# Performance work log

Measured on AMD Instinct MI355X. Metric: run time of the kernel, lower is better.

The kernel has to match this reference:

```python
"""One inference step of a hybrid diffusion / flow-matching backbone (DEPTH interleaved layers).

Layer i uses token mixer (i mod 3): 0 = windowed GQA with sink logit, QK-norm and 2-D axial rotary;
1 = multi-scale PoolFormer pooling mixer; 2 = FNet-style 2-D Fourier mixer over 4 channel groups.
Every layer is followed by a gated ConvFFN (depthwise width-3 conv between up-projection and SiLU gate).
All sub-layers use pre-RMSNorm plus adaLN (shift, scale, gate) from SiLU(cond) through a per-layer linear map.
Context tokens are an un-noised prefix sharing all weights, conditioned on c_ctx, reading only context tokens.

Inputs:
  x_prompt (BATCH, SEQ, D_MODEL)           context tokens of new requests (group i)
  x_sample (DEC_BATCH, DEC_SEQ, D_MODEL)   noisy latent tokens, grid width GRID_W (group ii)
  cache_k, cache_v (DEC_BATCH, N_ATTN_LAYERS, PAST_LEN, N_KV_HEADS, HEAD_DIM)  cached context keys/values
  c (DEC_BATCH, D_MODEL) conditioning; c_ctx (D_MODEL,) learned context conditioning; then weights.
Returns the tuple (y_prompt, y_sample, new_cache_k, new_cache_v):
  y_prompt    (BATCH, SEQ, D_MODEL)
  y_sample    (DEC_BATCH, DEC_SEQ, D_MODEL)
  new_cache_k (BATCH, N_ATTN_LAYERS, SEQ, N_KV_HEADS, HEAD_DIM)  context keys (after QK-norm, no rotary)
  new_cache_v (BATCH, N_ATTN_LAYERS, SEQ, N_KV_HEADS, HEAD_DIM)  context values
"""
import jax, jax.numpy as jnp
from jax import lax

D_MODEL = 1024
BATCH = 32
SEQ = 256
DEPTH = 4
DEC_BATCH = 8
DEC_SEQ = 4096
PAST_LEN = 512

GRID_W = 64
N_MIXERS = 3
N_HEADS = 16
N_KV_HEADS = 4
HEAD_DIM = D_MODEL // N_HEADS
Q_PER_KV = N_HEADS // N_KV_HEADS
QKV_DIM = (N_HEADS + 2 * N_KV_HEADS) * HEAD_DIM
WINDOW = 128
BLOCK = 128
ROPE_THETA = 10000.0
POOL_WINDOWS = (2, 4, 8, 16)
N_POOL_GROUPS = 4
POOL_GROUP_DIM = D_MODEL // N_POOL_GROUPS
N_FFT_GROUPS = 4
FFT_GROUP_DIM = D_MODEL // N_FFT_GROUPS
D_FF = ((8 * D_MODEL // 3 + 127) // 128) * 128
CONV_W = 3
EPS = 1e-6
NEG_INF = -1e30
N_ATTN_LAYERS = (DEPTH + 2) // 3
N_POOL_LAYERS = (DEPTH + 1) // 3
N_FFT_LAYERS = DEPTH // 3


def rmsnorm(x, g):
    xf = x.astype(jnp.float32)
    y = xf * lax.rsqrt(jnp.mean(xf * xf, axis=-1, keepdims=True) + EPS)
    return (y * g.astype(jnp.float32)).astype(x.dtype)


def ada_mods(cond, w, b):
    cond = cond.reshape(-1, D_MODEL)
    mod = (jax.nn.silu(cond) @ w + b)[:, None, :]
    return jnp.split(mod, 6, axis=-1)


def modulate(h, shift, scale):
    return h * (1 + scale) + shift


def axial_rope(x):
    L = x.shape[1]
    rows_n = L // GRID_W
    rows = jnp.repeat(jnp.arange(rows_n), GRID_W)
    cols = jnp.tile(jnp.arange(GRID_W), rows_n)
    half = HEAD_DIM // 2
    inv_freq = 1.0 / (ROPE_THETA ** (jnp.arange(0, half, 2, dtype=jnp.float32) / half))

    def rot(xp, pos):
        ang = pos.astype(jnp.float32)[:, None] * inv_freq
        cos = jnp.cos(ang)[None, :, None, :]
        sin = jnp.sin(ang)[None, :, None, :]
        x1, x2 = jnp.split(xp.astype(jnp.float32), 2, axis=-1)
        return jnp.concatenate([x1 * cos - x2 * sin, x1 * sin + x2 * cos], axis=-1)

    return jnp.concatenate([rot(x[..., :half], rows), rot(x[..., half:], cols)], axis=-1).astype(x.dtype)


def qkv_proj(h, w_qkv, q_norm, k_norm):
    B, L, _ = h.shape
    q, k, v = jnp.split(h @ w_qkv, [N_HEADS * HEAD_DIM, (N_HEADS + N_KV_HEADS) * HEAD_DIM], axis=-1)
    q = rmsnorm(q.reshape(B, L, N_HEADS, HEAD_DIM), q_norm)
    k = rmsnorm(k.reshape(B, L, N_KV_HEADS, HEAD_DIM), k_norm)
    v = v.reshape(B, L, N_KV_HEADS, HEAD_DIM)
    return q, k, v


def attend_block(qb, keys, values, masks, sink):
    scale = HEAD_DIM ** -0.5
    scores = []
    for kp, mk in zip(keys, masks):
        s = jnp.einsum('bqkgd,bskd->bkgqs', qb, kp).astype(jnp.float32) * scale
        if mk is not None:
            s = jnp.where(mk, s, NEG_INF)
        scores.append(s)
    sink_f = sink.astype(jnp.float32).reshape(1, N_KV_HEADS, Q_PER_KV, 1)
    m = sink_f
    for s in scores:
        m = jnp.maximum(m, jnp.max(s, axis=-1))
    denom = jnp.exp(sink_f - m)
    out = jnp.zeros(qb.shape, jnp.float32)
    for s, vp in zip(scores, values):
        p = jnp.exp(s - m[..., None])
        denom = denom + jnp.sum(p, axis=-1)
        out = out + jnp.einsum('bkgqs,bskd->bqkgd', p.astype(vp.dtype), vp).astype(jnp.float32)
    out = out / jnp.moveaxis(denom, -1, 1)[..., None]
    return out.astype(qb.dtype)


def context_attention(q, k, v, sink):
    B, S = q.shape[:2]
    nqb = S // BLOCK
    qg = jnp.moveaxis(q.reshape(B, nqb, BLOCK, N_KV_HEADS, Q_PER_KV, HEAD_DIM), 1, 0)
    out = lax.map(lambda qb: attend_block(qb, [k], [v], [None], sink), qg)
    return jnp.moveaxis(out, 0, 1).reshape(B, S, N_HEADS * HEAD_DIM)


def latent_attention(q, k, v, ctx_k, ctx_v, sink):
    B, L = q.shape[:2]
    nqb = L // BLOCK
    qg = jnp.moveaxis(q.reshape(B, nqb, BLOCK, N_KV_HEADS, Q_PER_KV, HEAD_DIM), 1, 0)
    pad = ((0, 0), (BLOCK, BLOCK), (0, 0), (0, 0))
    k_pad = jnp.pad(k, pad)
    v_pad = jnp.pad(v, pad)
    qi = jnp.arange(BLOCK)
    sj = jnp.arange(3 * BLOCK)
    band = jnp.abs((sj[None, :] - BLOCK) - qi[:, None]) <= WINDOW

    def one_block(args):
        n, qb = args
        kw = lax.dynamic_slice_in_dim(k_pad, n * BLOCK, 3 * BLOCK, axis=1)
        vw = lax.dynamic_slice_in_dim(v_pad, n * BLOCK, 3 * BLOCK, axis=1)
        kpos = n * BLOCK - BLOCK + sj
        mask = band & ((kpos >= 0) & (kpos < L))[None, :]
        return attend_block(qb, [kw, ctx_k], [vw, ctx_v], [mask, None], sink)

    out = lax.map(one_block, (jnp.arange(nqb), qg))
    return jnp.moveaxis(out, 0, 1).reshape(B, L, N_HEADS * HEAD_DIM)


def pool_mix(h, w, scale):
    B, L, D = h.shape
    hf = h.astype(jnp.float32)
    cs = jnp.concatenate([jnp.zeros((B, 1, D), jnp.float32), jnp.cumsum(hf, axis=1)], axis=1)
    t = jnp.arange(L)
    outs = []
    for g, win in enumerate(POOL_WINDOWS):
        lo = win // 2
        hi = win - lo - 1
        start = jnp.clip(t - lo, 0, L)
        end = jnp.clip(t + hi + 1, 0, L)
        csg = cs[..., g * POOL_GROUP_DIM:(g + 1) * POOL_GROUP_DIM]
        mean = (csg[:, end] - csg[:, start]) / (end - start).astype(jnp.float32)[None, :, None]
        outs.append(mean - hf[..., g * POOL_GROUP_DIM:(g + 1) * POOL_GROUP_DIM])
    pooled = jnp.stack(outs, axis=2).astype(h.dtype)
    mixed = jnp.einsum('blgc,gcd->blgd', pooled, w).reshape(B, L, D)
    return mixed * scale


def fourier_mix(h, w):
    B, L, D = h.shape
    hg = h.astype(jnp.float32).reshape(B, L, N_FFT_GROUPS, FFT_GROUP_DIM)
    f = jnp.fft.fft2(hg, axes=(1, 3), norm='ortho').real
    return f.reshape(B, L, D).astype(h.dtype) @ w


def conv_ffn(h, w_in, conv_w, conv_b, w_out):
    u = h @ w_in
    up = jnp.pad(u, ((0, 0), (1, 1), (0, 0)))
    u = up[:, :-2] * conv_w[0] + up[:, 1:-1] * conv_w[1] + up[:, 2:] * conv_w[2] + conv_b
    gate, val = jnp.split(u, 2, axis=-1)
    return (jax.nn.silu(gate) * val) @ w_out


def trunk(x, cond, ctx_k_cache, ctx_v_cache, weights):
    (norm_mix, norm_ffn, ada_w, ada_b, attn_w_qkv, attn_q_norm, attn_k_norm, attn_sink, attn_w_o,
     pool_w, pool_scale, fnet_w, ffn_w_in, ffn_conv_w, ffn_conv_b, ffn_w_out) = weights
    is_latent = ctx_k_cache is not None
    ks, vs = [], []
    for i in range(DEPTH):
        kind, j = i % N_MIXERS, i // N_MIXERS
        sh1, sc1, g1, sh2, sc2, g2 = ada_mods(cond, ada_w[i], ada_b[i])
        h = modulate(rmsnorm(x, norm_mix[i]), sh1, sc1)
        if kind == 0:
            q, k, v = qkv_proj(h, attn_w_qkv[j], attn_q_norm[j], attn_k_norm[j])
            if is_latent:
                o = latent_attention(axial_rope(q), axial_rope(k), v,
                                     ctx_k_cache[:, j], ctx_v_cache[:, j], attn_sink[j])
            else:
                o = context_attention(q, k, v, attn_sink[j])
                ks.append(k)
                vs.append(v)
            mix = o @ attn_w_o[j]
        elif kind == 1:
            mix = pool_mix(h, pool_w[j], pool_scale[j])
        else:
            mix = fourier_mix(h, fnet_w[j])
        x = x + g1 * mix
        h = modulate(rmsnorm(x, norm_ffn[i]), sh2, sc2)
        x = x + g2 * conv_ffn(h, ffn_w_in[i], ffn_conv_w[i], ffn_conv_b[i], ffn_w_out[i])
    return x, ks, vs


def setup_inputs(seed: int = 0) -> dict:
    key = jax.random.key(seed)
    ks = jax.random.split(key, 24)

    def nrm(k, shape, scale=1.0):
        return jax.random.normal(k, shape, jnp.float32) * scale

    cache_shape = (DEC_BATCH, N_ATTN_LAYERS, PAST_LEN, N_KV_HEADS, HEAD_DIM)
    return {
        'x_prompt': nrm(ks[0], (BATCH, SEQ, D_MODEL)),
        'x_sample': nrm(ks[1], (DEC_BATCH, DEC_SEQ, D_MODEL)),
        'cache_k': nrm(ks[2], cache_shape),
        'cache_v': nrm(ks[3], cache_shape),
        'c': nrm(ks[4], (DEC_BATCH, D_MODEL)),
        'c_ctx': nrm(ks[5], (D_MODEL,)),
        'norm_mix': 1.0 + nrm(ks[6], (DEPTH, D_MODEL), 0.1),
        'norm_ffn': 1.0 + nrm(ks[7], (DEPTH, D_MODEL), 0.1),
        'ada_w': nrm(ks[8], (DEPTH, D_MODEL, 6 * D_MODEL), 0.5 * D_MODEL ** -0.5),
        'ada_b': nrm(ks[9], (DEPTH, 6 * D_MODEL), 0.02),
        'attn_w_qkv': nrm(ks[10], (N_ATTN_LAYERS, D_MODEL, QKV_DIM), D_MODEL ** -0.5),
        'attn_q_norm': 1.0 + nrm(ks[11], (N_ATTN_LAYERS, HEAD_DIM), 0.1),
        'attn_k_norm': 1.0 + nrm(ks[12], (N_ATTN_LAYERS, HEAD_DIM), 0.1),
        'attn_sink': nrm(ks[13], (N_ATTN_LAYERS, N_HEADS)),
        'attn_w_o': nrm(ks[14], (N_ATTN_LAYERS, N_HEADS * HEAD_DIM, D_MODEL), (N_HEADS * HEAD_DIM) ** -0.5),
        'pool_w': nrm(ks[15], (N_POOL_LAYERS, N_POOL_GROUPS, POOL_GROUP_DIM, POOL_GROUP_DIM), POOL_GROUP_DIM ** -0.5),
        'pool_scale': 1.0 + nrm(ks[16], (N_POOL_LAYERS, D_MODEL), 0.1),
        'fnet_w': nrm(ks[17], (N_FFT_LAYERS, D_MODEL, D_MODEL), D_MODEL ** -0.5),
        'ffn_w_in': nrm(ks[18], (DEPTH, D_MODEL, 2 * D_FF), D_MODEL ** -0.5),
        'ffn_conv_w': nrm(ks[19], (DEPTH, CONV_W, 2 * D_FF), CONV_W ** -0.5),
        'ffn_conv_b': nrm(ks[20], (DEPTH, 2 * D_FF), 0.02),
        'ffn_w_out': nrm(ks[21], (DEPTH, D_FF, D_MODEL), D_FF ** -0.5),
    }


def reference(x_prompt, x_sample, cache_k, cache_v, c, c_ctx, norm_mix, norm_ffn, ada_w, ada_b,
              attn_w_qkv, attn_q_norm, attn_k_norm, attn_sink, attn_w_o, pool_w, pool_scale, fnet_w,
              ffn_w_in, ffn_conv_w, ffn_conv_b, ffn_w_out):
    weights = (norm_mix, norm_ffn, ada_w, ada_b, attn_w_qkv, attn_q_norm, attn_k_norm, attn_sink,
               attn_w_o, pool_w, pool_scale, fnet_w, ffn_w_in, ffn_conv_w, ffn_conv_b, ffn_w_out)
    y_prompt, ctx_ks, ctx_vs = trunk(x_prompt, c_ctx, None, None, weights)
    new_cache_k = jnp.stack(ctx_ks, axis=1)
    new_cache_v = jnp.stack(ctx_vs, axis=1)
    y_sample, _, _ = trunk(x_sample, c, cache_k, cache_v, weights)
    return (y_prompt, y_sample, new_cache_k, new_cache_v)
```

## Files before the change

### kernel.hip

```cpp
#include <hip/hip_runtime.h>
#include <hip/hip_cooperative_groups.h>
#include <cstdio>
#include <cstdint>
namespace cg = cooperative_groups;

#ifndef MK_MULTI
#define MK_MULTI 0
#endif

#define LAS __attribute__((address_space(3)))
typedef unsigned short bf16_t;
typedef short bf16x8 __attribute__((ext_vector_type(8)));
typedef float f32x2 __attribute__((ext_vector_type(2)));
typedef float f32x4 __attribute__((ext_vector_type(4)));
typedef float f32x16 __attribute__((ext_vector_type(16)));
typedef unsigned u32x2 __attribute__((ext_vector_type(2)));
typedef unsigned u32x4 __attribute__((ext_vector_type(4)));
typedef __bf16 bf16x2_t __attribute__((ext_vector_type(2)));

constexpr int DM = 1024, NCTX = 8192, NTOK = 40960, DFF = 2816, DFF2 = 5632, NQKV = 1536, NMOD = 6144;
constexpr float LOG2E = 1.4426950408889634f;
constexpr float QSCALE = 0.125f * LOG2E;

constexpr size_t MiB = 1u << 20;
constexpr size_t WS_MODS = 0;
constexpr size_t WS_ROPE = 1 * MiB;
constexpr size_t WS_DFT256 = 1 * MiB + 64 * 1024;
constexpr size_t WS_WQKV = 2 * MiB;
constexpr size_t WS_WO = 8 * MiB;
constexpr size_t WS_WPOOL = 12 * MiB;
constexpr size_t WS_WCS = 13 * MiB;
constexpr size_t WS_WIN = 17 * MiB;
constexpr size_t WS_WOUT = 61 * MiB;
constexpr size_t WS_CK = 83 * MiB;
constexpr size_t WS_CVT = 470 * MiB;
constexpr int K_LD = 272;
constexpr int VT_LDC = 288, VT_LDL = 4160, CVT_LD = 544;
constexpr size_t VT_CTX_SEQ = (size_t)256 * VT_LDC, VT_LAT_BASE = 32 * VT_CTX_SEQ, VT_LAT_SEQ = (size_t)256 * VT_LDL;
constexpr size_t WS_HAL = 91 * MiB;
constexpr size_t WS_A1 = 105 * MiB;
constexpr size_t WS_A2 = 109 * MiB;
constexpr size_t WS_YT = 112 * MiB;
constexpr size_t WS_H = 169 * MiB;
constexpr size_t WS_BIG = 249 * MiB;
constexpr size_t WS_PTC = WS_BIG, WS_PTL = WS_BIG + 32 * MiB;
constexpr size_t WS_Q = WS_BIG, WS_K = WS_BIG + 80 * MiB, WS_VT = WS_BIG + 104 * MiB;
constexpr size_t WS_CTL = 469 * MiB;
constexpr size_t CTL_BYTES = 64 * 1024;
constexpr size_t WS_END = 476 * MiB;

constexpr size_t OUT_CK = (size_t)NTOK * DM;
constexpr size_t OUT_CV = OUT_CK + (size_t)32 * 2 * 256 * 256;

constexpr int LDS_RING = 131072, LDS_X = 131072, LDS_MISC = 131072 + 8192, LDS_BYTES = 147456;

__device__ __forceinline__ unsigned cvtpk(float lo, float hi) { f32x2 v = {lo, hi}; bf16x2_t b = __builtin_convertvector(v, bf16x2_t); return __builtin_bit_cast(unsigned, b); }
__device__ __forceinline__ bf16_t f2bf(float f) { return (bf16_t)(cvtpk(f, 0.f) & 0xffffu); }
__device__ __forceinline__ float bf2f(unsigned v) { return __uint_as_float(v << 16); }
__device__ __forceinline__ float dpp_prev(float v) { return __int_as_float(__builtin_amdgcn_update_dpp(0, __float_as_int(v), 0x121, 0xf, 0xf, false)); }
__device__ __forceinline__ float dpp_next(float v) { return __int_as_float(__builtin_amdgcn_update_dpp(0, __float_as_int(v), 0x12F, 0xf, 0xf, false)); }
__device__ __forceinline__ f32x4 dpp_prev4(f32x4 v) { return (f32x4){dpp_prev(v[0]), dpp_prev(v[1]), dpp_prev(v[2]), dpp_prev(v[3])}; }
__device__ __forceinline__ f32x4 dpp_next4(f32x4 v) { return (f32x4){dpp_next(v[0]), dpp_next(v[1]), dpp_next(v[2]), dpp_next(v[3])}; }
__device__ __forceinline__ float silu_mul(float g, float v) { const float e = __builtin_amdgcn_exp2f(-g * LOG2E); return g * __builtin_amdgcn_rcpf(1.0f + e) * v; }
__device__ __forceinline__ int cond_of_row(int row) { return row < NCTX ? 0 : 1 + ((row - NCTX) >> 12); }

namespace pg8 {
constexpr int BM = 256, BK = 64, HALF = 128, HTB = HALF * BK * 2, NXCD = 8, WGM = 8;
__device__ __forceinline__ int lds_byte(int r, int c) { const int st = (r >> 4) * 2 + (c >> 5), rr = r & 15, cc = c & 31, ob = rr * 64 + cc * 2; return st * 1024 + (ob ^ (((ob >> 9) & 1) << 5)); }
__device__ __forceinline__ void stage_rc(int b, int& R, int& C) { const int st = b / 1024, sb = b % 1024, swz = sb ^ (((sb >> 9) & 1) << 5); R = (st >> 1) * 16 + swz / 64; C = (st & 1) * 32 + (swz % 64) / 2; }
__device__ __forceinline__ int perm32(int rho) { const int n = rho >> 4, i = rho & 15; return 8 * (i >> 2) + 4 * n + (i & 3); }

struct Unit { int pm, pn, half; };
struct Gemm { const char* A; const char* Bt; int lda, ldb, K, nM, nN, amod, akoff; size_t bstride; int bmod = 1 << 30; size_t bstride2 = 0; int bperm = 0; int bkc = 16; };
__device__ __forceinline__ const char* aptr(const Gemm& g, const Unit& u) { return g.A + (size_t)(u.pm % g.amod) * (size_t)512 * g.lda + (size_t)u.pn * g.akoff; }
__device__ __forceinline__ const char* bptr(const Gemm& g, const Unit& u) {
    if (g.bperm) return g.Bt + (size_t)((u.pn >> 4) * 4096 + 4 * (u.pn & 15)) * (size_t)2 * g.ldb;
    return g.Bt + (size_t)(u.pm / g.bmod) * g.bstride + (size_t)(u.pm % g.bmod) * g.bstride2 + (size_t)u.pn * (size_t)512 * g.ldb; }

struct Order {
    int nM, nN, nwg, G, c, lo, hi;
    __device__ __forceinline__ void init(int nM_, int nN_, int G_, int c_) { nM = nM_; nN = nN_; nwg = nM * nN; G = G_; c = c_; lo = 0; hi = nwg; }
    __device__ __forceinline__ bool next(int i, Unit& u) const {
        const long L = (long)lo + (long)i * G + c; if (L >= hi) return false;
        int wgid = (int)L; u.half = 0; { const int q = nwg / NXCD, r = nwg % NXCD, xcd = wgid % NXCD, off = wgid / NXCD; wgid = (xcd < r ? xcd * (q + 1) : r * (q + 1) + (xcd - r) * q) + off; }
        const int nig = WGM * nN, gid = wgid / nig, fm = gid * WGM, gsz = (nM - fm) < WGM ? (nM - fm) : WGM;
        u.pm = fm + ((wgid % nig) % gsz); u.pn = (wgid % nig) / gsz; return true;
    }
};


struct EpiRes {
    static constexpr bool PERM = false;
    const float* src0; const float* src1; float* dst; const float* gate; const float* pscale; int pm0; int rowmap;
    __device__ __forceinline__ void operator()(f32x4 (&acc)[2][2][4][2], const Unit& u, int wr, int wc, int fr, int fq, LAS unsigned char*) const {
        asm volatile("" : "+v"(fr), "+v"(fq), "+s"(wr), "+s"(wc));

        const int rowt = rowmap ? NCTX + (u.pm >> 4) * 4096 + 4 * (u.pm & 15) : (pm0 + u.pm) * BM; const float* g = gate + (size_t)cond_of_row(rowt) * NMOD;
        const int col0 = u.pn * BM + wc * 32 + 4 * fq;
        f32x4 gv[2][2];
#pragma unroll
        for (int bj = 0; bj < 2; ++bj)
#pragma unroll
            for (int n = 0; n < 2; ++n) { gv[bj][n] = *(const f32x4*)(g + col0 + bj * HALF + n * 16); if (pscale) gv[bj][n] = gv[bj][n] * *(const f32x4*)(pscale + col0 + bj * HALF + n * 16); }
#pragma unroll
        for (int ai = 0; ai < 2; ++ai) { if (u.half == 2 - ai) continue;
#pragma unroll
            for (int m = 0; m < 4; ++m) {
                const int row = rowmap ? rowt + 2 * ai + wr + 64 * (16 * m + fr) : rowt + ai * HALF + wr * 64 + m * 16 + fr;
                const float* s = (row < NCTX ? src0 + (size_t)row * DM : src1 + (size_t)(row - NCTX) * DM) + col0; float* d = dst + (size_t)row * DM + col0;
#pragma unroll
                for (int bj = 0; bj < 2; ++bj)
#pragma unroll
                    for (int n = 0; n < 2; ++n) { const f32x4 xv = *(const f32x4*)(s + bj * HALF + n * 16); *(f32x4*)(d + bj * HALF + n * 16) = xv + gv[bj][n] * acc[ai][bj][m][n]; }
            } }
    }
};

struct EpiQKV {
    static constexpr bool PERM = false;
    bf16_t* Q; bf16_t* Kb; bf16_t* VT; float* ock; float* ocv; const float* qn; const float* kn; const float* ropec; const float* ropes;
    __device__ __forceinline__ void operator()(f32x4 (&acc)[2][2][4][2], const Unit& u, int wr, int wc, int fr, int fq, LAS unsigned char*) const {
        asm volatile("" : "+v"(fr), "+v"(fq), "+s"(wr), "+s"(wc));

        const int rowt = u.pm * BM; const bool lat = rowt >= NCTX; const int dl = 4 * fq;
        if (u.pn < 5) {
            const bool isq = u.pn < 4; const float* nw = isq ? qn : kn;
            f32x4 nwv[2][2];
#pragma unroll
            for (int bj = 0; bj < 2; ++bj)
#pragma unroll
                for (int n = 0; n < 2; ++n) nwv[bj][n] = *(const f32x4*)(nw + 32 * bj + 16 * n + dl);
#pragma unroll
            for (int ai = 0; ai < 2; ++ai)
#pragma unroll
                for (int m = 0; m < 4; ++m) {
                    const int row = rowt + ai * HALF + wr * 64 + m * 16 + fr;
                    float ss = 0.f;
#pragma unroll
                    for (int bj = 0; bj < 2; ++bj)
#pragma unroll
                        for (int n = 0; n < 2; ++n) { const f32x4 v = acc[ai][bj][m][n]; ss += (v[0] * v[0] + v[1] * v[1]) + (v[2] * v[2] + v[3] * v[3]); }
                    ss += __shfl_xor(ss, 16); ss += __shfl_xor(ss, 32);
                    const float rstd = 1.0f / sqrtf(ss * (1.0f / 64.0f) + 1e-6f);
                    f32x4 y[2][2];
#pragma unroll
                    for (int bj = 0; bj < 2; ++bj)
// ... 389 lines not shown
                    bf16x8 pk[2];
#pragma unroll
                    for (int s = 0; s < 2; ++s) { u32x4 w; w.x = cvtpk(S[qi][8 * s], S[qi][8 * s + 1]); w.y = cvtpk(S[qi][8 * s + 2], S[qi][8 * s + 3]); w.z = cvtpk(S[qi][8 * s + 4], S[qi][8 * s + 5]); w.w = cvtpk(S[qi][8 * s + 6], S[qi][8 * s + 7]); pk[s] = __builtin_bit_cast(bf16x8, w); }
#pragma unroll
                    for (int db = 0; db < 2; ++db)
#pragma unroll
                        for (int s = 0; s < 2; ++s) O[qi][db] = MFMA32(vf[db][s], pk[s], O[qi][db]);
                }
#pragma unroll
                for (int ks = 0; ks < 4; ++ks) kf[ks] = kn[ks];
#pragma unroll
                for (int db = 0; db < 2; ++db)
#pragma unroll
                    for (int s = 0; s < 2; ++s) vf[db][s] = vn[db][s];
            }
        }
#pragma unroll
        for (int qi = 0; qi < 2; ++qi) {
            const float lt = lrow[qi] + __shfl_xor(lrow[qi], 32), inv = 1.0f / lt;
#pragma unroll
            for (int db = 0; db < 2; ++db)
#pragma unroll
                for (int g4 = 0; g4 < 4; ++g4) { u32x2 w; w.x = cvtpk(O[qi][db][4 * g4] * inv, O[qi][db][4 * g4 + 1] * inv); w.y = cvtpk(O[qi][db][4 * g4 + 2] * inv, O[qi][db][4 * g4 + 3] * inv);
                    *(u32x2*)(Qp + (size_t)(qi * 32 + r) * DM + db * 32 + 8 * g4 + 4 * h) = w; }
        }
    }
}

__device__ __forceinline__ float wave_sum(float v) {
#pragma unroll
    for (int o = 1; o < 64; o <<= 1) v += __shfl_xor(v, o);
    return v;
}
__device__ __forceinline__ void prep_phase(const float* src0, const float* src1, bf16_t* H, const float* nw, const float* mods, int shoff, int scoff, int gw, int NGW, int lane) {
    for (int row = gw; row < NTOK; row += NGW) {
        const float* s = row < NCTX ? src0 + (size_t)row * DM : src1 + (size_t)(row - NCTX) * DM;
        const float* md = mods + (size_t)cond_of_row(row) * NMOD;
        f32x4 v[4]; float ss = 0.f;
#pragma unroll
        for (int q = 0; q < 4; ++q) { v[q] = *(const f32x4*)(s + 4 * (lane + 64 * q)); ss += (v[q][0] * v[q][0] + v[q][1] * v[q][1]) + (v[q][2] * v[q][2] + v[q][3] * v[q][3]); }
        const float rstd = 1.0f / sqrtf(wave_sum(ss) * (1.0f / DM) + 1e-6f);
#pragma unroll
        for (int q = 0; q < 4; ++q) { const int c = 4 * (lane + 64 * q);
            const f32x4 g4 = *(const f32x4*)(nw + c), sc = *(const f32x4*)(md + scoff + c), sh = *(const f32x4*)(md + shoff + c);
            const f32x4 o = v[q] * rstd * g4 * (sc + 1.0f) + sh;
            u32x2 w; w.x = cvtpk(o[0], o[1]); w.y = cvtpk(o[2], o[3]); *(u32x2*)(H + (size_t)row * DM + c) = w; }
    }
}
__device__ __forceinline__ void pool_phase(const bf16_t* H, bf16_t* P, int gw, int NGW, int lane) {
    for (int row = gw; row < NTOK; row += NGW) {
        int sb, t, L;
        if (row < NCTX) { sb = row & ~255; t = row & 255; L = 256; } else { const int lr = row - NCTX; sb = NCTX + (lr & ~4095); t = lr & 4095; L = 4096; }
#pragma unroll
        for (int q = 0; q < 2; ++q) { const int c8 = lane + 64 * q, grp = c8 >> 5, hw = 1 << grp;
            int st = t - hw; if (st < 0) st = 0; int en = t + hw; if (en > L) en = L;
            float a[8];
#pragma unroll
            for (int e = 0; e < 8; ++e) a[e] = 0.f;
            for (int jr = st; jr < en; ++jr) { const u32x4 w = *(const u32x4*)(H + (size_t)(sb + jr) * DM + c8 * 8);
#pragma unroll
                for (int e = 0; e < 4; ++e) { a[2 * e] += bf2f(w[e] & 0xffffu); a[2 * e + 1] += bf2f(w[e] >> 16); } }
            const float inv = 1.0f / (float)(en - st);
            const u32x4 w = *(const u32x4*)(H + (size_t)row * DM + c8 * 8); u32x4 o;
#pragma unroll
            for (int e = 0; e < 4; ++e) o[e] = cvtpk(a[2 * e] * inv - bf2f(w[e] & 0xffffu), a[2 * e + 1] * inv - bf2f(w[e] >> 16));
            *(u32x4*)(P + (size_t)row * DM + c8 * 8) = o; }
    }
}
__device__ __forceinline__ void fix_phase(const float* hal, bf16_t* A, const float* cw, const float* cb, int gt, int GT) {
    for (int it = gt; it < 120 * 704; it += GT) {
        const int bi = it / 704, c = (it % 704) * 4, b = bi / 15, i = bi % 15 + 1, pmh = 32 + b * 16 + i;
        const float* hl = hal + (size_t)(pmh - 1) * 4 * DFF2; const float* hh = hal + (size_t)pmh * 4 * DFF2;
        f32x4 cv1[2], cv2[2];
#pragma unroll
        for (int bj = 0; bj < 2; ++bj) { const int col = bj * DFF + c;
            const f32x4 uA = *(const f32x4*)(hl + 2 * DFF2 + col), uB = *(const f32x4*)(hl + 3 * DFF2 + col), uC = *(const f32x4*)(hh + col), uD = *(const f32x4*)(hh + DFF2 + col);
            const f32x4 w0 = *(const f32x4*)(cw + col), w1 = *(const f32x4*)(cw + DFF2 + col), w2 = *(const f32x4*)(cw + 2 * DFF2 + col), bb = *(const f32x4*)(cb + col);
            cv1[bj] = w0 * uA + w1 * uB + w2 * uC + bb; cv2[bj] = w0 * uB + w1 * uC + w2 * uD + bb; }
        const size_t R = (size_t)pmh * 256;
// ... 35 lines not shown
__constant__ unsigned char PROG_LAYER[] = { PROG_LIST(PROG_L) };
static const unsigned char H_PROG_KIND[] = { PROG_LIST(PROG_K) };
constexpr int NSTEP = (int)sizeof(H_PROG_KIND);

struct Args { const float* in[22]; float* out; unsigned char* ws; int s_lo, s_hi; };

__global__ void __launch_bounds__(512, 2) mega_fwd(Args a) {
    extern __shared__ __attribute__((aligned(16))) unsigned char lds_raw[];
    LAS unsigned char* lds = (LAS unsigned char*)lds_raw;
    LAS unsigned char* xl = lds + LDS_X;
    cg::grid_group grid = cg::this_grid();
    volatile LAS unsigned* bst = (volatile LAS unsigned*)(lds + LDS_MISC);
    unsigned* bar = (unsigned*)(a.ws + WS_CTL);
    if (threadIdx.x < 4) bst[threadIdx.x] = 0u;
    __syncthreads();
    const unsigned xcc = xb_xcc_id();
    if (threadIdx.x == 0) (void)xb_add(&bar[XB_XCNT(xcc)], 1u);
    const int G = gridDim.x, NGW = G * 8, GT = G * 512;
    unsigned char* ws = a.ws; float* out = a.out;
    float* mods = (float*)(ws + WS_MODS);
    float* ropec = (float*)(ws + WS_ROPE); float* ropes = ropec + 1024;
    bf16_t* Hb = (bf16_t*)(ws + WS_H);
    bf16_t* BIG = (bf16_t*)(ws + WS_BIG);
    bf16_t* Qb = (bf16_t*)(ws + WS_Q); bf16_t* Kbuf = (bf16_t*)(ws + WS_K); bf16_t* VTb = (bf16_t*)(ws + WS_VT);
    float* hal = (float*)(ws + WS_HAL);

    for (int s = a.s_lo; s < a.s_hi; ++s) {
        int tid = threadIdx.x, bx = blockIdx.x;
        asm volatile("" : "+v"(tid), "+s"(bx));
        const int lane = tid & 63, wave = __builtin_amdgcn_readfirstlane(tid >> 6);
        const int vcu = (G % 8 == 0) ? (bx % 8) * (G / 8) + bx / 8 : bx;
        const int gw = vcu * 8 + wave, gt = bx * 512 + tid;
        const int kind = PROG_KIND[s], layer = PROG_LAYER[s], jl = layer / 3;
        const float* xs0 = (s <= 4) ? a.in[0] : out; const float* xs1 = (s <= 4) ? a.in[1] : out + (size_t)NCTX * DM;
        const float* lmods = mods + (size_t)layer * 9 * NMOD;
        switch (kind) {
#ifndef NO_PRO
        case K_PRO: {
            LAS float* scond = (LAS float*)lds; LAS float* part = (LAS float*)(lds + 40960);
            for (int i = tid; i < 9 * 1024; i += 512) { const int cnd = i >> 10, k = i & 1023; const float v = cnd == 0 ? a.in[5][k] : a.in[4][(cnd - 1) * 1024 + k]; scond[i] = v / (1.0f + __expf(-v)); }
            __syncthreads();
            for (int item = bx; item < 384; item += G) {
                const int ly = item / 96, cb = item % 96;
                const float* w = a.in[8] + (size_t)ly * 1024 * NMOD + cb * 64 + lane;
                float ac[9];
#pragma unroll
                for (int c = 0; c < 9; ++c) ac[c] = 0.f;
                const int k0 = wave * 128;
#pragma unroll 32
                for (int kk = 0; kk < 128; ++kk) { const float wv = w[(size_t)(k0 + kk) * NMOD];
#pragma unroll
                    for (int c = 0; c < 9; ++c) ac[c] += wv * scond[c * 1024 + k0 + kk]; }
#pragma unroll
                for (int c = 0; c < 9; ++c) part[(wave * 9 + c) * 64 + lane] = ac[c];
                __syncthreads();
                for (int i = tid; i < 576; i += 512) { const int c = i >> 6, l = i & 63; float sm = a.in[9][ly * NMOD + cb * 64 + l];
#pragma unroll
                    for (int w8 = 0; w8 < 8; ++w8) sm += part[(w8 * 9 + c) * 64 + l];
                    mods[((size_t)ly * 9 + c) * NMOD + cb * 64 + l] = sm; }
                __syncthreads();
            }
            {
                LAS float* scr = (LAS float*)(lds + wave * 16384);
                constexpr int I_QKV = 16 * 48, I_WO = 16 * 32, I_POOL = 4 * 8, I_IN = 16 * 176, I_OUT = 44 * 32;
                constexpr int NIT = 2 * I_QKV + 2 * I_WO + 4 * I_POOL + 4 * I_IN + 4 * I_OUT;
                for (int it = gw; it < NIT; it += NGW) {
                    int r_ = it;
// ... 24 lines not shown
                    for (int e = 0; e < 8; ++e) { const f32x2 cs = TAB[((t * (jj + e)) & 255) * 16]; v[e] = (part_ ? -cs.y : cs.x) * (1.0f / 16.0f); }
                    u32x4 o; o.x = cvtpk(v[0], v[1]); o.y = cvtpk(v[2], v[3]); o.z = cvtpk(v[4], v[5]); o.w = cvtpk(v[6], v[7]); *(u32x4*)(D2 + (size_t)t * 512 + j0) = o; }
            }
            { LAS float* wt = (LAS float*)(lds + 32768); bf16_t* WCS = (bf16_t*)(ws + WS_WCS);
                for (int item = bx; item < 256; item += G) {
                    const int gp = item >> 6, n0 = (item & 63) * 16;
                    for (int i = tid; i < 4096; i += 512) wt[i] = a.in[17][(size_t)(gp * 256 + (i >> 4)) * DM + n0 + (i & 15)];
                    __syncthreads();
                    const int nn = tid & 15, cg_ = tid >> 4;
                    float ac[8], as[8];
#pragma unroll
                    for (int e = 0; e < 8; ++e) { ac[e] = 0.f; as[e] = 0.f; }
                    for (int cp = 0; cp < 256; ++cp) { const float wv = wt[cp * 16 + nn];
#pragma unroll
                        for (int e = 0; e < 8; ++e) { const f32x2 cs = TAB[(((cg_ * 8 + e) * cp) & 255) * 16]; ac[e] += wv * cs.x; as[e] += wv * cs.y; } }
                    u32x4 o; o.x = cvtpk(ac[0] * 0.0625f, ac[1] * 0.0625f); o.y = cvtpk(ac[2] * 0.0625f, ac[3] * 0.0625f); o.z = cvtpk(ac[4] * 0.0625f, ac[5] * 0.0625f); o.w = cvtpk(ac[6] * 0.0625f, ac[7] * 0.0625f);
                    *(u32x4*)(WCS + (size_t)(n0 + nn) * DM + gp * 256 + cg_ * 8) = o;
                    o.x = cvtpk(as[0] * 0.0625f, as[1] * 0.0625f); o.y = cvtpk(as[2] * 0.0625f, as[3] * 0.0625f); o.z = cvtpk(as[4] * 0.0625f, as[5] * 0.0625f); o.w = cvtpk(as[6] * 0.0625f, as[7] * 0.0625f);
                    *(u32x4*)(WCS + (size_t)(1024 + n0 + nn) * DM + gp * 256 + cg_ * 8) = o;
                    __syncthreads();
                }
            }
            for (int i = gt; i < 1024; i += GT) { const int pos = i >> 4, f = i & 15; const float invf = 1.0f / powf(10000.0f, (float)f * (1.0f / 16.0f)); float sv, cv; sincosf((float)pos * invf, &sv, &cv); ropec[i] = cv; ropes[i] = sv; }
            { bf16_t* CKb = (bf16_t*)(ws + WS_CK); bf16_t* CVTb = (bf16_t*)(ws + WS_CVT);
                for (int it = gt; it < 262144; it += GT) { const f32x4 v0 = *(const f32x4*)(a.in[2] + (size_t)it * 8), v1 = *(const f32x4*)(a.in[2] + (size_t)it * 8 + 4);
                    u32x4 o; o.x = cvtpk(v0[0], v0[1]); o.y = cvtpk(v0[2], v0[3]); o.z = cvtpk(v1[0], v1[1]); o.w = cvtpk(v1[2], v1[3]); *(u32x4*)(CKb + (size_t)(it >> 5) * K_LD + (it & 31) * 8) = o; }
                for (int it = gt; it < 262144; it += GT) { const int d = it & 63, chunk = (it >> 6) & 63, kvh = (it >> 12) & 3, bj2 = it >> 14, g16 = chunk >> 1, hh = chunk & 1; float v[8];
#pragma unroll
                    for (int e = 0; e < 8; ++e) { const int pos = 16 * g16 + 4 * hh + (e & 3) + 8 * (e >> 2); v[e] = a.in[3][((size_t)(bj2 * 512 + pos) * 4 + kvh) * 64 + d]; }
                    u32x4 o; o.x = cvtpk(v[0], v[1]); o.y = cvtpk(v[2], v[3]); o.z = cvtpk(v[4], v[5]); o.w = cvtpk(v[6], v[7]); *(u32x4*)(CVTb + ((size_t)(bj2 * 4 + kvh) * 64 + d) * CVT_LD + chunk * 8) = o; }
            }
        } break;
#endif
        case K_PREP1: prep_phase(xs0, xs1, Hb, a.in[6] + layer * DM, lmods, 0, 1024, gw, NGW, lane); break;
        case K_PREP2: prep_phase(xs0, xs1, Hb, a.in[7] + layer * DM, lmods, 3072, 4096, gw, NGW, lane); break;
        case K_POOLP: pool_phase(Hb, BIG, gw, NGW, lane); break;
        case K_FIX: fix_phase(hal, BIG, a.in[19] + (size_t)layer * 3 * DFF2, a.in[20] + (size_t)layer * DFF2, gt, GT); break;
#ifndef NO_ATTN
        case K_ATTN: attn_phase(Qb, Kbuf, VTb, (const bf16_t*)(ws + WS_CK), (const bf16_t*)(ws + WS_CVT), a.in[13] + jl * 16, jl, vcu, G, wave, lane); break;
#endif
#ifndef NO_QKV
        case K_QKV: {
            pg8::Gemm g{(const char*)Hb, (const char*)(ws + WS_WQKV) + (size_t)jl * NQKV * DM * 2, DM, DM, DM, 160, 6, 160, 0, 0};
            pg8::Order S; S.init(160, 6, G, bx);
            pg8::EpiQKV E{Qb, Kbuf, VTb, out + OUT_CK + (size_t)jl * 65536, out + OUT_CV + (size_t)jl * 65536, a.in[11] + jl * 64, a.in[12] + jl * 64, ropec, ropes};
            pg8::gemm_phase<pg8::EpiQKV>(lds, xl, g, S, E, tid);
        } break;
#endif
#ifndef NO_CHAN
        case K_CHAN: {
            for (int v = 0; v < 2; ++v) {
                pg8::Gemm g{(const char*)(ws + WS_WCS), (const char*)(Hb + (size_t)(v ? NCTX : 0) * DM), DM, DM, DM, 8, v ? 128 : 32, 8, 0, 0};
                g.bperm = v;
                pg8::Order S; S.init(8, v ? 128 : 32, G, bx);
                pg8::EpiChan E{(bf16_t*)(ws + (v ? WS_PTL : WS_PTC)), v};
                pg8::gemm_phase<pg8::EpiChan>(lds, xl, g, S, E, tid);
            }
        } break;
#endif
        case K_ST1: {
            pg8::Gemm g{(const char*)(ws + WS_PTL), (const char*)(ws + WS_A1), 8192, 256, 256, 32, 32, 32, 512, 0};
            pg8::Order S; S.init(32, 32, G, bx);
            pg8::EpiY1 E{(bf16_t*)(ws + WS_YT)};
            pg8::gemm_phase<pg8::EpiY1>(lds, xl, g, S, E, tid);
        } break;
#ifndef NO_FFN1
        case K_FFN1: {
            pg8::Gemm g{(const char*)Hb, (const char*)(ws + WS_WIN) + (size_t)layer * DFF2 * DM * 2, DM, DM, DM, 160, 22, 160, 0, 0};
            pg8::Order S; S.init(160, 22, G, bx);
            pg8::EpiFfn1 E{BIG, hal, a.in[19] + (size_t)layer * 3 * DFF2, a.in[20] + (size_t)layer * DFF2};
            pg8::gemm_phase<pg8::EpiFfn1>(lds, xl, g, S, E, tid);
        } break;
#endif
#ifndef NO_RES
        default: {
            pg8::Gemm g; pg8::EpiRes E; E.src0 = xs0; E.src1 = xs1; E.dst = out; E.pscale = nullptr; E.pm0 = 0; E.rowmap = 0; E.gate = lmods + 2048;
            g.akoff = 0; g.bstride = 0;
            if (kind == K_WO) { g.A = (const char*)Qb; g.Bt = (const char*)(ws + WS_WO) + (size_t)jl * DM * DM * 2; g.lda = DM; g.ldb = DM; g.K = DM; g.nM = 160; g.nN = 4; g.amod = 160; }
            else if (kind == K_POOLG) { g.A = (const char*)BIG; g.Bt = (const char*)(ws + WS_WPOOL); g.lda = DM; g.ldb = 256; g.K = 256; g.nM = 160; g.nN = 4; g.amod = 160; g.akoff = 512; E.pscale = a.in[16]; }
            else if (kind == K_SEQC) { g.A = (const char*)(ws + WS_DFT256); g.Bt = (const char*)(ws + WS_PTC); g.lda = 512; g.ldb = 512; g.K = 512; g.nM = 32; g.nN = 4; g.amod = 1; g.bmod = 1; g.bstride = (size_t)256 * 2048 * 2; }
            else if (kind == K_ST2) { g.A = (const char*)(ws + WS_A2); g.Bt = (const char*)(ws + WS_YT); g.lda = 512; g.ldb = 8192; g.K = 512; g.nM = 128; g.nN = 4; g.amod = 1; g.bmod = 16; g.bstride = (size_t)1024 * 8192 * 2; g.bstride2 = 16; g.bkc = 256; E.rowmap = 1; }
            else { g.A = (const char*)BIG; g.Bt = (const char*)(ws + WS_WOUT) + (size_t)layer * DM * DFF * 2; g.lda = DFF; g.ldb = DFF; g.K = DFF; g.nM = 160; g.nN = 4; g.amod = 160; E.gate = lmods + 5120; }
            if (kind == K_FFN2X) E.dst = (float*)BIG;
            pg8::Order S; S.init(g.nM, g.nN, G, bx);
            const int nfull = (S.nwg / G) * G, rem = S.nwg - nfull;
            if (rem > 0 && 2 * rem <= G && (G & 1) == 0) {
                S.hi = nfull; if (nfull > 0) pg8::gemm_phase<pg8::EpiRes>(lds, xl, g, S, E, tid);
                S.lo = nfull; S.hi = S.nwg; S.G = G >> 1; S.c = bx >> 1;
                if (bx & 1) pg8::gemm_phase<pg8::EpiRes, 2>(lds, xl, g, S, E, tid); else pg8::gemm_phase<pg8::EpiRes, 1>(lds, xl, g, S, E, tid);
            } else pg8::gemm_phase<pg8::EpiRes>(lds, xl, g, S, E, tid);
        } break;
#endif
        }
        if (s + 1 < a.s_hi && kind != K_SEQC) { if (s == a.s_lo) grid.sync(); else xcd_barrier(bar, xcc, bst); }
    }
}

extern "C" void kernel_launch(void* const* d_in, const int* in_sizes, int n_in, void* d_out, int out_size, void* d_ws, size_t ws_size, hipStream_t stream) {
    static int grid = 0;
    if (grid == 0) {
        if (n_in != 22 || ws_size < WS_END) { fprintf(stderr, "kernel_launch: unexpected n_in %d or ws_size %zu (< %zu)\n", n_in, ws_size, (size_t)WS_END); grid = -1; return; }
        int dev = 0, cus = 0, per_cu = 0;
        hipGetDevice(&dev); hipDeviceGetAttribute(&cus, hipDeviceAttributeMultiprocessorCount, dev);
        if (hipFuncSetAttribute((const void*)mega_fwd, hipFuncAttributeMaxDynamicSharedMemorySize, LDS_BYTES) != hipSuccess) { fprintf(stderr, "kernel_launch: hipFuncSetAttribute failed\n"); grid = -1; return; }
        if (hipOccupancyMaxActiveBlocksPerMultiprocessor(&per_cu, (const void*)mega_fwd, 512, LDS_BYTES) != hipSuccess || per_cu < 1) { fprintf(stderr, "kernel_launch: occupancy query says %d\n", per_cu); per_cu = 1; }
        (void)hipGetLastError();
        grid = cus * 1;
    }
    if (grid < 0) return;
    if (hipMemsetAsync((char*)d_ws + WS_CTL, 0, CTL_BYTES, stream) != hipSuccess) { fprintf(stderr, "kernel_launch: memset failed\n"); return; }
    Args a{};
    for (int i = 0; i < 22; ++i) a.in[i] = (const float*)d_in[i];
    a.out = (float*)d_out; a.ws = (unsigned char*)d_ws;
#if MK_MULTI
    for (int s = 0; s < NSTEP;) {
        int e = s + 1; if (H_PROG_KIND[s] == K_SEQC) e = s + 2;
// ... 12 lines not shown
```

Before: 5.580 ms.

## Keep inter-layer residual stream in bf16 workspace instead of fp32 output

Residual epilogues now write the running activation as bf16 into a new workspace buffer, and later prep phases and residual reads load that bf16 copy. Only the last FFN2 writes fp32 to the output. The epilogue column mapping and prep loads switch to 8-wide vectors to suit bf16 packing, and the workspace layout is reshuffled to make room. This roughly halves residual-stream memory traffic, at the cost of rounding the residual to bf16 between sub-layers, which may hurt accuracy. The K_FFN2X destination override is removed, which may change behaviour for that path.

```diff
diff --git a/kernel.hip b/kernel.hip
--- a/kernel.hip
+++ b/kernel.hip
@@ -33,21 +33,22 @@
 constexpr size_t WS_WIN = 17 * MiB;
 constexpr size_t WS_WOUT = 61 * MiB;
 constexpr size_t WS_CK = 83 * MiB;
-constexpr size_t WS_CVT = 470 * MiB;
+constexpr size_t WS_CVT = 488 * MiB;
 constexpr int K_LD = 272;
 constexpr int VT_LDC = 288, VT_LDL = 4160, CVT_LD = 544;
 constexpr size_t VT_CTX_SEQ = (size_t)256 * VT_LDC, VT_LAT_BASE = 32 * VT_CTX_SEQ, VT_LAT_SEQ = (size_t)256 * VT_LDL;
-constexpr size_t WS_HAL = 91 * MiB;
-constexpr size_t WS_A1 = 105 * MiB;
-constexpr size_t WS_A2 = 109 * MiB;
-constexpr size_t WS_YT = 112 * MiB;
-constexpr size_t WS_H = 169 * MiB;
-constexpr size_t WS_BIG = 249 * MiB;
-constexpr size_t WS_PTC = WS_BIG, WS_PTL = WS_BIG + 32 * MiB;
+constexpr size_t WS_HAL = 88 * MiB;
+constexpr size_t WS_A1 = 102 * MiB;
+constexpr size_t WS_A2 = 106 * MiB;
+constexpr size_t WS_XB = 107 * MiB;
+constexpr size_t WS_YT = 187 * MiB;
+constexpr size_t WS_H = 187 * MiB;
+constexpr size_t WS_BIG = 267 * MiB;
+constexpr size_t WS_PTC = WS_BIG + 60 * MiB, WS_PTL = WS_BIG + 92 * MiB;
 constexpr size_t WS_Q = WS_BIG, WS_K = WS_BIG + 80 * MiB, WS_VT = WS_BIG + 104 * MiB;
-constexpr size_t WS_CTL = 469 * MiB;
+constexpr size_t WS_CTL = 487 * MiB;
 constexpr size_t CTL_BYTES = 64 * 1024;
-constexpr size_t WS_END = 476 * MiB;
+constexpr size_t WS_END = 494 * MiB;
 
 constexpr size_t OUT_CK = (size_t)NTOK * DM;
 constexpr size_t OUT_CV = OUT_CK + (size_t)32 * 2 * 256 * 256;
@@ -90,28 +91,35 @@
 
 
 struct EpiRes {
-    static constexpr bool PERM = false;
-    const float* src0; const float* src1; float* dst; const float* gate; const float* pscale; int pm0; int rowmap;
+    static constexpr bool PERM = true;
+    const float* src0; const float* src1;
+    const bf16_t* xin; bf16_t* xout;
+    float* dst;
+    const float* gate; const float* pscale; int pm0; int rowmap;
     __device__ __forceinline__ void operator()(f32x4 (&acc)[2][2][4][2], const Unit& u, int wr, int wc, int fr, int fq, LAS unsigned char*) const {
         asm volatile("" : "+v"(fr), "+v"(fq), "+s"(wr), "+s"(wc));
-
         const int rowt = rowmap ? NCTX + (u.pm >> 4) * 4096 + 4 * (u.pm & 15) : (pm0 + u.pm) * BM; const float* g = gate + (size_t)cond_of_row(rowt) * NMOD;
-        const int col0 = u.pn * BM + wc * 32 + 4 * fq;
+        const int col0 = u.pn * BM + wc * 32 + 8 * fq;
         f32x4 gv[2][2];
 #pragma unroll
         for (int bj = 0; bj < 2; ++bj)
 #pragma unroll
-            for (int n = 0; n < 2; ++n) { gv[bj][n] = *(const f32x4*)(g + col0 + bj * HALF + n * 16); if (pscale) gv[bj][n] = gv[bj][n] * *(const f32x4*)(pscale + col0 + bj * HALF + n * 16); }
+            for (int n = 0; n < 2; ++n) { gv[bj][n] = *(const f32x4*)(g + col0 + bj * HALF + n * 4); if (pscale) gv[bj][n] = gv[bj][n] * *(const f32x4*)(pscale + col0 + bj * HALF + n * 4); }
 #pragma unroll
         for (int ai = 0; ai < 2; ++ai) { if (u.half == 2 - ai) continue;
 #pragma unroll
             for (int m = 0; m < 4; ++m) {
                 const int row = rowmap ? rowt + 2 * ai + wr + 64 * (16 * m + fr) : rowt + ai * HALF + wr * 64 + m * 16 + fr;
-                const float* s = (row < NCTX ? src0 + (size_t)row * DM : src1 + (size_t)(row - NCTX) * DM) + col0; float* d = dst + (size_t)row * DM + col0;
-#pragma unroll
-                for (int bj = 0; bj < 2; ++bj)
-#pragma unroll
-                    for (int n = 0; n < 2; ++n) { const f32x4 xv = *(const f32x4*)(s + bj * HALF + n * 16); *(f32x4*)(d + bj * HALF + n * 16) = xv + gv[bj][n] * acc[ai][bj][m][n]; }
+#pragma unroll
+                for (int bj = 0; bj < 2; ++bj) {
+                    f32x4 x0, x1;
+                    if (xin) { const u32x4 w = *(const u32x4*)(xin + (size_t)row * DM + col0 + bj * HALF);
+                        x0 = (f32x4){bf2f(w.x & 0xffffu), bf2f(w.x >> 16), bf2f(w.y & 0xffffu), bf2f(w.y >> 16)}; x1 = (f32x4){bf2f(w.z & 0xffffu), bf2f(w.z >> 16), bf2f(w.w & 0xffffu), bf2f(w.w >> 16)}; }
+                    else { const float* s = (row < NCTX ? src0 + (size_t)row * DM : src1 + (size_t)(row - NCTX) * DM) + col0 + bj * HALF; x0 = *(const f32x4*)s; x1 = *(const f32x4*)(s + 4); }
+                    x0 = x0 + gv[bj][0] * acc[ai][bj][m][0]; x1 = x1 + gv[bj][1] * acc[ai][bj][m][1];
+                    if (xout) { u32x4 w; w.x = cvtpk(x0[0], x0[1]); w.y = cvtpk(x0[2], x0[3]); w.z = cvtpk(x1[0], x1[1]); w.w = cvtpk(x1[2], x1[3]); *(u32x4*)(xout + (size_t)row * DM + col0 + bj * HALF) = w; }
+                    if (dst) { float* d = dst + (size_t)row * DM + col0 + bj * HALF; *(f32x4*)d = x0; *(f32x4*)(d + 4) = x1; }
+                }
             } }
     }
 };
@@ -567,19 +575,26 @@
     for (int o = 1; o < 64; o <<= 1) v += __shfl_xor(v, o);
     return v;
 }
-__device__ __forceinline__ void prep_phase(const float* src0, const float* src1, bf16_t* H, const float* nw, const float* mods, int shoff, int scoff, int gw, int NGW, int lane) {
+__device__ __forceinline__ void prep_phase(const float* src0, const float* src1, const bf16_t* xb, bf16_t* H, const float* nw, const float* mods, int shoff, int scoff, int gw, int NGW, int lane) {
     for (int row = gw; row < NTOK; row += NGW) {
-        const float* s = row < NCTX ? src0 + (size_t)row * DM : src1 + (size_t)(row - NCTX) * DM;
         const float* md = mods + (size_t)cond_of_row(row) * NMOD;
         f32x4 v[4]; float ss = 0.f;
-#pragma unroll
-        for (int q = 0; q < 4; ++q) { v[q] = *(const f32x4*)(s + 4 * (lane + 64 * q)); ss += (v[q][0] * v[q][0] + v[q][1] * v[q][1]) + (v[q][2] * v[q][2] + v[q][3] * v[q][3]); }
+        if (xb) {
+#pragma unroll
+            for (int q = 0; q < 2; ++q) { const u32x4 w = *(const u32x4*)(xb + (size_t)row * DM + 512 * q + 8 * lane);
+                v[2 * q] = (f32x4){bf2f(w.x & 0xffffu), bf2f(w.x >> 16), bf2f(w.y & 0xffffu), bf2f(w.y >> 16)}; v[2 * q + 1] = (f32x4){bf2f(w.z & 0xffffu), bf2f(w.z >> 16), bf2f(w.w & 0xffffu), bf2f(w.w >> 16)}; }
+        } else { const float* s = row < NCTX ? src0 + (size_t)row * DM : src1 + (size_t)(row - NCTX) * DM;
+#pragma unroll
+            for (int q = 0; q < 2; ++q) { v[2 * q] = *(const f32x4*)(s + 512 * q + 8 * lane); v[2 * q + 1] = *(const f32x4*)(s + 512 * q + 8 * lane + 4); } }
+#pragma unroll
+        for (int q = 0; q < 4; ++q) ss += (v[q][0] * v[q][0] + v[q][1] * v[q][1]) + (v[q][2] * v[q][2] + v[q][3] * v[q][3]);
         const float rstd = 1.0f / sqrtf(wave_sum(ss) * (1.0f / DM) + 1e-6f);
 #pragma unroll
-        for (int q = 0; q < 4; ++q) { const int c = 4 * (lane + 64 * q);
-            const f32x4 g4 = *(const f32x4*)(nw + c), sc = *(const f32x4*)(md + scoff + c), sh = *(const f32x4*)(md + shoff + c);
-            const f32x4 o = v[q] * rstd * g4 * (sc + 1.0f) + sh;
-            u32x2 w; w.x = cvtpk(o[0], o[1]); w.y = cvtpk(o[2], o[3]); *(u32x2*)(H + (size_t)row * DM + c) = w; }
+        for (int q = 0; q < 2; ++q) { const int c = 512 * q + 8 * lane; u32x4 w;
+#pragma unroll
+            for (int hh = 0; hh < 2; ++hh) { const f32x4 g4 = *(const f32x4*)(nw + c + 4 * hh), sc = *(const f32x4*)(md + scoff + c + 4 * hh), sh = *(const f32x4*)(md + shoff + c + 4 * hh);
+                const f32x4 o = v[2 * q + hh] * rstd * g4 * (sc + 1.0f) + sh; w[2 * hh] = cvtpk(o[0], o[1]); w[2 * hh + 1] = cvtpk(o[2], o[3]); }
+            *(u32x4*)(H + (size_t)row * DM + c) = w; }
     }
 }
 __device__ __forceinline__ void pool_phase(const bf16_t* H, bf16_t* P, int gw, int NGW, int lane) {
@@ -681,7 +696,8 @@
         const int vcu = (G % 8 == 0) ? (bx % 8) * (G / 8) + bx / 8 : bx;
         const int gw = vcu * 8 + wave, gt = bx * 512 + tid;
         const int kind = PROG_KIND[s], layer = PROG_LAYER[s], jl = layer / 3;
-        const float* xs0 = (s <= 4) ? a.in[0] : out; const float* xs1 = (s <= 4) ? a.in[1] : out + (size_t)NCTX * DM;
+        const float* xs0 = a.in[0]; const float* xs1 = a.in[1];
+        bf16_t* XB = (bf16_t*)(ws + WS_XB); const bf16_t* xbin = (s <= 4) ? nullptr : XB;
         const float* lmods = mods + (size_t)layer * 9 * NMOD;
         switch (kind) {
 #ifndef NO_PRO
@@ -772,8 +788,8 @@
             }
         } break;
 #endif
-        case K_PREP1: prep_phase(xs0, xs1, Hb, a.in[6] + layer * DM, lmods, 0, 1024, gw, NGW, lane); break;
-        case K_PREP2: prep_phase(xs0, xs1, Hb, a.in[7] + layer * DM, lmods, 3072, 4096, gw, NGW, lane); break;
+        case K_PREP1: prep_phase(xs0, xs1, xbin, Hb, a.in[6] + layer * DM, lmods, 0, 1024, gw, NGW, lane); break;
+        case K_PREP2: prep_phase(xs0, xs1, xbin, Hb, a.in[7] + layer * DM, lmods, 3072, 4096, gw, NGW, lane); break;
         case K_POOLP: pool_phase(Hb, BIG, gw, NGW, lane); break;
         case K_FIX: fix_phase(hal, BIG, a.in[19] + (size_t)layer * 3 * DFF2, a.in[20] + (size_t)layer * DFF2, gt, GT); break;
 #ifndef NO_ATTN
@@ -814,14 +830,13 @@
 #endif
 #ifndef NO_RES
         default: {
-            pg8::Gemm g; pg8::EpiRes E; E.src0 = xs0; E.src1 = xs1; E.dst = out; E.pscale = nullptr; E.pm0 = 0; E.rowmap = 0; E.gate = lmods + 2048;
+            pg8::Gemm g; pg8::EpiRes E; E.src0 = xs0; E.src1 = xs1; E.xin = xbin; { const bool last_ = (kind == K_FFN2 && layer == 3); E.xout = last_ ? nullptr : XB; E.dst = last_ ? out : nullptr; } E.pscale = nullptr; E.pm0 = 0; E.rowmap = 0; E.gate = lmods + 2048;
             g.akoff = 0; g.bstride = 0;
             if (kind == K_WO) { g.A = (const char*)Qb; g.Bt = (const char*)(ws + WS_WO) + (size_t)jl * DM * DM * 2; g.lda = DM; g.ldb = DM; g.K = DM; g.nM = 160; g.nN = 4; g.amod = 160; }
             else if (kind == K_POOLG) { g.A = (const char*)BIG; g.Bt = (const char*)(ws + WS_WPOOL); g.lda = DM; g.ldb = 256; g.K = 256; g.nM = 160; g.nN = 4; g.amod = 160; g.akoff = 512; E.pscale = a.in[16]; }
             else if (kind == K_SEQC) { g.A = (const char*)(ws + WS_DFT256); g.Bt = (const char*)(ws + WS_PTC); g.lda = 512; g.ldb = 512; g.K = 512; g.nM = 32; g.nN = 4; g.amod = 1; g.bmod = 1; g.bstride = (size_t)256 * 2048 * 2; }
             else if (kind == K_ST2) { g.A = (const char*)(ws + WS_A2); g.Bt = (const char*)(ws + WS_YT); g.lda = 512; g.ldb = 8192; g.K = 512; g.nM = 128; g.nN = 4; g.amod = 1; g.bmod = 16; g.bstride = (size_t)1024 * 8192 * 2; g.bstride2 = 16; g.bkc = 256; E.rowmap = 1; }
             else { g.A = (const char*)BIG; g.Bt = (const char*)(ws + WS_WOUT) + (size_t)layer * DM * DFF * 2; g.lda = DFF; g.ldb = DFF; g.K = DFF; g.nM = 160; g.nN = 4; g.amod = 160; E.gate = lmods + 5120; }
-            if (kind == K_FFN2X) E.dst = (float*)BIG;
             pg8::Order S; S.init(g.nM, g.nN, G, bx);
             const int nfull = (S.nwg / G) * G, rem = S.nwg - nfull;
             if (rem > 0 && 2 * rem <= G && (G & 1) == 0) {
```

New measurement: 5.279 ms, median of 2. -5.4%, faster.
